# Optimization experiments

Measured on AMD Instinct MI355X. Metric: run time of the kernel, lower is better.

## Reference

```python
import math, functools
import jax, jax.numpy as jnp
from jax import lax
import numpy as np

D_MODEL = 1024
BATCH = 4
SEQ = 4096
DEPTH = 4
DEC_BATCH = 8
DEC_SEQ = 64
PAST_LEN = 1024

CHUNK = 64
Q_BLOCK = 128
HEAD_DIM = 64
D_RWKV = D_MODEL // 2
N_RWKV_HEADS = D_RWKV // HEAD_DIM
LORA_DECAY = 64
LORA_ICLR = 64
N_DIFF_HEADS = D_MODEL // (4 * HEAD_DIM)
D_DIFF = N_DIFF_HEADS * 2 * HEAD_DIM
PLE_DIM = 256
NORM_EPS = 1e-6
GN_EPS = 64e-5
SUBLN_EPS = 1e-5
NEG_INF = -1e30
SHIFT_COLS = 3 * D_RWKV + LORA_DECAY + LORA_ICLR
RWKV_SIZES = (D_RWKV, D_RWKV, D_RWKV, LORA_DECAY, LORA_ICLR)
IN_SIZES = (SHIFT_COLS, D_RWKV, D_DIFF, D_DIFF, D_DIFF, D_DIFF, D_MODEL, D_MODEL)
IN_COLS = SHIFT_COLS + D_RWKV + 4 * D_DIFF + 2 * D_MODEL


def _split_points(sizes):
    return [int(s) for s in np.cumsum(sizes)[:-1]]


def rms_norm(x, g, eps=NORM_EPS):
    xf = x.astype(jnp.float32)
    y = xf * lax.rsqrt(jnp.mean(xf * xf, axis=-1, keepdims=True) + eps)
    return (y * g.astype(jnp.float32)).astype(x.dtype)


def head_group_norm(o, g, b):
    mu = jnp.mean(o, axis=-1, keepdims=True)
    var = jnp.mean(jnp.square(o - mu), axis=-1, keepdims=True)
    hn = o.shape[-2:]
    y = (o - mu) * lax.rsqrt(var + GN_EPS)
    y = y * g.astype(jnp.float32).reshape(hn) + b.astype(jnp.float32).reshape(hn)
    return y.reshape(o.shape[:-2] + (hn[0] * hn[1],))


def alibi_slopes():
    return jnp.asarray([2.0 ** (-8.0 * (h + 1) / N_DIFF_HEADS) for h in range(N_DIFF_HEADS)], dtype=jnp.float32)


def diff_attend(q, k, v, q_pos, k_pos, lam):
    s = jnp.einsum('bqhmd,bkhmd->bhmqk', q, k).astype(jnp.float32) * (HEAD_DIM ** -0.5)
    dist = jnp.abs(q_pos[:, None] - k_pos[None, :]).astype(jnp.float32)
    bias = -alibi_slopes()[:, None, None] * dist
    allowed = (k_pos[None, :] // CHUNK) <= (q_pos[:, None] // CHUNK)
    s = jnp.where(allowed, s + bias[:, None], NEG_INF)
    p = jax.nn.softmax(s, axis=-1)
    attn = p[:, :, 0] - lam * p[:, :, 1]
    return jnp.einsum('bhqk,bkhe->bqhe', attn.astype(v.dtype), v)


def prompt_attention(q, k, v, lam):
    b, t = q.shape[:2]
    nb = t // Q_BLOCK
    pos = jnp.arange(t, dtype=jnp.int32)
    qb = jnp.moveaxis(q.reshape((b, nb, Q_BLOCK) + q.shape[2:]), 1, 0)
    pb = pos.reshape(nb, Q_BLOCK)
    ob = lax.map(lambda blk: diff_attend(blk[0], k, v, blk[1], pos, lam), (qb, pb))
    return jnp.moveaxis(ob, 0, 1).reshape((b, t) + ob.shape[3:])


def sample_attention(q, k, v, lam, k_cache, v_cache):
    past, t = k_cache.shape[1], q.shape[1]
    k_all = jnp.concatenate([k_cache.astype(k.dtype), k], axis=1)
    v_all = jnp.concatenate([v_cache.astype(v.dtype), v], axis=1)
    k_pos = jnp.arange(past + t, dtype=jnp.int32)
    return diff_attend(q, k_all, v_all, k_pos[past:], k_pos, lam)


def wkv_scan(r, w, k, v, kk, a, s0):
    def step(S, inp):
        r_t, w_t, k_t, v_t, kk_t, a_t = inp
        S = (S * w_t[:, :, None, :]
             - jnp.einsum('bhvk,bhk->bhv', S, kk_t)[..., None] * (kk_t * a_t)[:, :, None, :]
             + v_t[..., :, None] * k_t[:, :, None, :])
        return S, jnp.einsum('bhvk,bhk->bhv', S, r_t)
    xs = tuple(jnp.moveaxis(u, 1, 0) for u in (r, w, k, v, kk, a))
    s_final, o = lax.scan(step, s0, xs)
    return jnp.moveaxis(o, 0, 1), s_final


def trunk_layer(x, p_emb, lp, layer_idx, shift_prev, wkv_prev, attend):
    b, t, _ = x.shape
    f32 = jnp.float32
    h = rms_norm(x, lp['norm_g'])
    z = h @ lp['w_in']
    z_shift, gate_r, q, k, v, gate_a, mg_r, mg_a = jnp.split(z, _split_points(IN_SIZES), axis=-1)

    z_prev = jnp.concatenate([shift_prev[:, None, :].astype(z.dtype), z_shift[:, :-1]], axis=1)
    zs = z_shift + (z_prev - z_shift) * lp['shift_mu']
    r_, k_, v_, wd, ad = jnp.split(zs, _split_points(RWKV_SIZES), axis=-1)
    w_log = -jax.nn.softplus(-(lp['decay_w0'] + jnp.tanh(wd) @ lp['decay_w2']).astype(f32)) - 0.5
    decay = jnp.exp(-jnp.exp(w_log))
    a = jax.nn.sigmoid((lp['iclr_a0'] + ad @ lp['iclr_a2']).astype(f32))

    def heads(u):
        return u.astype(f32).reshape(b, t, N_RWKV_HEADS, HEAD_DIM)

    kk = heads(k_ * lp['k_k'])
    kk = kk / jnp.maximum(jnp.sqrt(jnp.sum(kk * kk, axis=-1, keepdims=True)), 1e-12)
    kf = k_.astype(f32) * (1.0 + (a - 1.0) * lp['k_a'].astype(f32))
    rh, kh, vh, ah = heads(r_), heads(kf), heads(v_), heads(a)
    o_r, wkv_new = wkv_scan(rh, heads(decay), kh, vh, kk, ah, wkv_prev.astype(f32))
    bonus = jnp.sum(rh * kh * lp['r_k'].astype(f32), axis=-1, keepdims=True) * vh
    o_r = head_group_norm(o_r, lp['lnx_g'], lp['lnx_b']) + bonus.reshape(b, t, D_RWKV)
    o_r = o_r.astype(x.dtype) * jax.nn.silu(gate_r)

    qh = rms_norm(q.reshape(b, t, N_DIFF_HEADS, 2, HEAD_DIM), lp['q_norm_g'])
    kh_a = rms_norm(k.reshape(b, t, N_DIFF_HEADS, 2, HEAD_DIM), lp['k_norm_g'])
    vh_a = v.reshape(b, t, N_DIFF_HEADS, 2 * HEAD_DIM)
    lam_init = 0.8 - 0.6 * math.exp(-0.3 * layer_idx)
    lam = (jnp.exp(jnp.sum(lp['lambda_q1'].astype(f32) * lp['lambda_k1'].astype(f32)))
           - jnp.exp(jnp.sum(lp['lambda_q2'].astype(f32) * lp['lambda_k2'].astype(f32))) + lam_init)
    o_a = attend(qh, kh_a, vh_a, lam)
    o_a = rms_norm(o_a, lp['subln_g'], SUBLN_EPS) * (1.0 - lam_init)
    o_a = o_a.reshape(b, t, D_DIFF) * jax.nn.silu(gate_a)

    u = jax.nn.sigmoid(mg_r) * (o_r @ lp['w_br_r']) + jax.nn.sigmoid(mg_a) * (o_a @ lp['w_br_a'])
    x = x + u @ lp['w_out']
    e = p_emb @ lp['ple_w']
    x = x + e * jax.nn.sigmoid(rms_norm(x, lp['ple_norm_g']) @ lp['ple_gate_w'])
    return x, kh_a, vh_a, wkv_new.astype(x.dtype), z_shift[:, -1]


def setup_inputs(seed: int = 0) -> dict:
    key = jax.random.key(seed)
    ks = iter(jax.random.split(key, 48))
    f32 = jnp.float32

    def nrm(shape, scale):
        return jax.random.normal(next(ks), shape, f32) * scale

    L = DEPTH
    return {
        'x_prompt': nrm((BATCH, SEQ, D_MODEL), 1.0),
        'x_sample': nrm((DEC_BATCH, DEC_SEQ, D_MODEL), 1.0),
        'p_prompt': nrm((DEPTH, BATCH, SEQ, PLE_DIM), 1.0),
        'p_sample': nrm((DEPTH, DEC_BATCH, DEC_SEQ, PLE_DIM), 1.0),
        'cache_k': nrm((L, DEC_BATCH, PAST_LEN, N_DIFF_HEADS, 2, HEAD_DIM), 1.0),
        'cache_v': nrm((L, DEC_BATCH, PAST_LEN, N_DIFF_HEADS, 2 * HEAD_DIM), 1.0),
        'state_wkv': nrm((L, DEC_BATCH, N_RWKV_HEADS, HEAD_DIM, HEAD_DIM), 0.5),
        'state_shift': nrm((L, DEC_BATCH, SHIFT_COLS), 1.0),
        'norm_g': 1.0 + nrm((L, D_MODEL), 0.02),
        'w_in': nrm((L, D_MODEL, IN_COLS), D_MODEL ** -0.5),
        'shift_mu': jax.random.uniform(next(ks), (L, SHIFT_COLS), f32),
        'decay_w0': jax.random.uniform(next(ks), (L, D_RWKV), f32, -3.0, 0.0),
        'decay_w2': nrm((L, LORA_DECAY, D_RWKV), 0.5 * LORA_DECAY ** -0.5),
        'iclr_a0': nrm((L, D_RWKV), 0.5),
        'iclr_a2': nrm((L, LORA_ICLR, D_RWKV), 0.5 * LORA_ICLR ** -0.5),
        'k_k': 0.85 + nrm((L, D_RWKV), 0.05),
        'k_a': 1.0 + nrm((L, D_RWKV), 0.05),
        'r_k': nrm((L, N_RWKV_HEADS, HEAD_DIM), 0.1),
        'lnx_g': 1.0 + nrm((L, D_RWKV), 0.02),
        'lnx_b': nrm((L, D_RWKV), 0.02),
        'q_norm_g': 1.0 + nrm((L, HEAD_DIM), 0.02),
        'k_norm_g': 1.0 + nrm((L, HEAD_DIM), 0.02),
        'lambda_q1': nrm((L, HEAD_DIM), 0.1),
        'lambda_k1': nrm((L, HEAD_DIM), 0.1),
        'lambda_q2': nrm((L, HEAD_DIM), 0.1),
        'lambda_k2': nrm((L, HEAD_DIM), 0.1),
        'subln_g': 1.0 + nrm((L, 2 * HEAD_DIM), 0.02),
        'w_br_r': nrm((L, D_RWKV, D_MODEL), D_RWKV ** -0.5),
        'w_br_a': nrm((L, D_DIFF, D_MODEL), D_DIFF ** -0.5),
        'w_out': nrm((L, D_MODEL, D_MODEL), D_MODEL ** -0.5),
        'ple_w': nrm((L, PLE_DIM, D_MODEL), 0.5 * PLE_DIM ** -0.5),
        'ple_gate_w': nrm((L, D_MODEL, D_MODEL), D_MODEL ** -0.5),
        'ple_norm_g': 1.0 + nrm((L, D_MODEL), 0.02),
    }


def reference(x_prompt, x_sample, p_prompt, p_sample, cache_k, cache_v, state_wkv, state_shift,
              norm_g, w_in, shift_mu, decay_w0, decay_w2, iclr_a0, iclr_a2, k_k, k_a, r_k,
              lnx_g, lnx_b, q_norm_g, k_norm_g, lambda_q1, lambda_k1, lambda_q2, lambda_k2,
              subln_g, w_br_r, w_br_a, w_out, ple_w, ple_gate_w, ple_norm_g):
    y_p, y_s = x_prompt, x_sample
    kp_l, vp_l, wp_l, sp_l, ks_l, vs_l, ws_l, ss_l = [], [], [], [], [], [], [], []
    b_p = x_prompt.shape[0]
    for i in range(DEPTH):
        lp = dict(norm_g=norm_g[i], w_in=w_in[i], shift_mu=shift_mu[i], decay_w0=decay_w0[i],
                  decay_w2=decay_w2[i], iclr_a0=iclr_a0[i], iclr_a2=iclr_a2[i], k_k=k_k[i],
                  k_a=k_a[i], r_k=r_k[i], lnx_g=lnx_g[i], lnx_b=lnx_b[i], q_norm_g=q_norm_g[i],
                  k_norm_g=k_norm_g[i], lambda_q1=lambda_q1[i], lambda_k1=lambda_k1[i],
                  lambda_q2=lambda_q2[i], lambda_k2=lambda_k2[i], subln_g=subln_g[i],
                  w_br_r=w_br_r[i], w_br_a=w_br_a[i], w_out=w_out[i], ple_w=ple_w[i],
                  ple_gate_w=ple_gate_w[i], ple_norm_g=ple_norm_g[i])
        zero_shift = jnp.zeros((b_p, SHIFT_COLS), x_prompt.dtype)
        zero_wkv = jnp.zeros((b_p, N_RWKV_HEADS, HEAD_DIM, HEAD_DIM), jnp.float32)
        y_p, kp, vp, wp, sp = trunk_layer(y_p, p_prompt[i], lp, i, zero_shift, zero_wkv, prompt_attention)
        att_s = functools.partial(sample_attention, k_cache=cache_k[i], v_cache=cache_v[i])
        y_s, ks_, vs_, ws_, ss_ = trunk_layer(y_s, p_sample[i], lp, i, state_shift[i], state_wkv[i], att_s)
        kp_l.append(kp); vp_l.append(vp); wp_l.append(wp); sp_l.append(sp)
        ks_l.append(ks_); vs_l.append(vs_); ws_l.append(ws_); ss_l.append(ss_)
    return (y_p, y_s, jnp.stack(kp_l), jnp.stack(vp_l), jnp.stack(wp_l), jnp.stack(sp_l),
            jnp.stack(ks_l), jnp.stack(vs_l), jnp.stack(ws_l), jnp.stack(ss_l))
```

## Files before the change

kernel.hip:

```cpp
#include <hip/hip_runtime.h>
#include <hip/hip_cooperative_groups.h>
#include <stdint.h>
#include <stdio.h>
namespace cg = cooperative_groups;

#ifndef MEGA
#define MEGA 1
#endif

typedef unsigned short bf16_t;
typedef short bf16x8 __attribute__((ext_vector_type(8)));
typedef short s16x4 __attribute__((ext_vector_type(4)));
typedef float f32x4 __attribute__((ext_vector_type(4)));
typedef float f32x2 __attribute__((ext_vector_type(2)));
typedef float f32x16 __attribute__((ext_vector_type(16)));
typedef unsigned u32x4 __attribute__((ext_vector_type(4)));
typedef unsigned u32x2 __attribute__((ext_vector_type(2)));
typedef __bf16 bfv2 __attribute__((ext_vector_type(2)));

#define DI __device__ __forceinline__
#define XCD_BAR_WORDS 3456
DI int tid_() { int t = threadIdx.x; asm volatile("" : "+v"(t)); return t; }

constexpr int DM = 1024, MP = 16384, MS = 512, MT = 16896, NZ = 6272, NL = 4;
constexpr int C_GR = 1664, C_Q = 2176, C_K = 2688, C_V = 3200, C_GA = 3712, C_MR = 4224, C_MA = 5248;
constexpr int SHC = 1664;
constexpr size_t O_YP = 0, O_YS = 16777216, O_KP = 17301504, O_VP = 50855936, O_WP = 84410368, O_SP = 84934656,
                 O_KS = 84961280, O_VS = 86009856, O_WS = 87058432, O_SS = 88107008;

struct Params {
  const float *xp, *xs, *pp, *ps, *ck, *cv, *swkv, *sshift;
  const float *norm_g, *w_in, *shift_mu, *decay_w0, *decay_w2, *iclr_a0, *iclr_a2, *k_k, *k_a, *r_k, *lnx_g, *lnx_b,
      *qng, *kng, *lq1, *lk1, *lq2, *lk2, *subln_g, *w_br_r, *w_br_a, *w_out, *ple_w, *ple_gate_w, *ple_norm_g;
  float* out;
  bf16_t *wt_in, *wt_brr, *wt_bra, *wt_out, *wt_ple, *wt_gate, *w2t, *a2t;
  bf16_t *hn, *z, *vtp, *vts, *kc, *vct, *o_r, *o_a;
  bf16_t *cPT, *cG, *cRT, *cOI, *cBA;
  unsigned* bar;
};

DI unsigned pk2(float a, float b) { f32x2 v = {a, b}; bfv2 r = __builtin_convertvector(v, bfv2); return __builtin_bit_cast(unsigned, r); }
DI float bf_lo(unsigned u) { return __uint_as_float(u << 16); }
DI float bf_hi(unsigned u) { return __uint_as_float(u & 0xffff0000u); }
DI float bf1(bf16_t u) { return __uint_as_float(((unsigned)u) << 16); }
DI float sigmoidf_(float x) { return 1.0f / (1.0f + __expf(-x)); }
DI float siluf_(float x) { return x / (1.0f + __expf(-x)); }

DI void tr_tile(const float* __restrict__ src, int ld_src, bf16_t* __restrict__ dst, int ld_dst, float* sm) {
  const int tid = tid_();
  const int r = tid >> 4, c4 = (tid & 15) * 4;
#pragma unroll
  for (int i = 0; i < 4; ++i) {
    const int row = r + 16 * i;
    f32x4 v = *(const f32x4*)(src + (size_t)row * ld_src + c4);
    sm[row * 65 + c4 + 0] = v[0]; sm[row * 65 + c4 + 1] = v[1]; sm[row * 65 + c4 + 2] = v[2]; sm[row * 65 + c4 + 3] = v[3];
  }
  __syncthreads();
  const int n = tid >> 2, ks = (tid & 3) * 16;
  u32x4 o0, o1;
  o0[0] = pk2(sm[(ks + 0) * 65 + n], sm[(ks + 1) * 65 + n]);   o0[1] = pk2(sm[(ks + 2) * 65 + n], sm[(ks + 3) * 65 + n]);
  o0[2] = pk2(sm[(ks + 4) * 65 + n], sm[(ks + 5) * 65 + n]);   o0[3] = pk2(sm[(ks + 6) * 65 + n], sm[(ks + 7) * 65 + n]);
  o1[0] = pk2(sm[(ks + 8) * 65 + n], sm[(ks + 9) * 65 + n]);   o1[1] = pk2(sm[(ks + 10) * 65 + n], sm[(ks + 11) * 65 + n]);
  o1[2] = pk2(sm[(ks + 12) * 65 + n], sm[(ks + 13) * 65 + n]); o1[3] = pk2(sm[(ks + 14) * 65 + n], sm[(ks + 15) * 65 + n]);
  *(u32x4*)(dst + (size_t)n * ld_dst + ks) = o0;
  *(u32x4*)(dst + (size_t)n * ld_dst + ks + 8) = o1;
  __syncthreads();
}

constexpr int WCONV_TILES = 1568 + 128 + 128 + 256 + 64 + 256 + 8 + 8;
DI void wconv_tile(const Params& p, int l, int t, float* sm) {
  const float* src; bf16_t* dst; int K, N;
  if (t < 1568) { src = p.w_in + (size_t)l * 1024 * NZ; dst = p.wt_in; K = 1024; N = NZ; }
  else if ((t -= 1568) < 128) { src = p.w_br_r + (size_t)l * 512 * 1024; dst = p.wt_brr; K = 512; N = 1024; }
  else if ((t -= 128) < 128) { src = p.w_br_a + (size_t)l * 512 * 1024; dst = p.wt_bra; K = 512; N = 1024; }
  else if ((t -= 128) < 256) { src = p.w_out + (size_t)l * 1024 * 1024; dst = p.wt_out; K = 1024; N = 1024; }
  else if ((t -= 256) < 64) { src = p.ple_w + (size_t)l * 256 * 1024; dst = p.wt_ple; K = 256; N = 1024; }
  else if ((t -= 64) < 256) { src = p.ple_gate_w + (size_t)l * 1024 * 1024; dst = p.wt_gate; K = 1024; N = 1024; }
  else if ((t -= 256) < 8) { src = p.decay_w2 + (size_t)l * 64 * 512; dst = p.w2t; K = 64; N = 512; }
  else { t -= 8; src = p.iclr_a2 + (size_t)l * 64 * 512; dst = p.a2t; K = 64; N = 512; }
  const int ntn = N / 64; const int tk = t / ntn, tn = t % ntn;
  tr_tile(src + (size_t)(tk * 64) * N + tn * 64, N, dst + (size_t)(tn * 64) * K + tk * 64, K, sm);
}

DI const float* x_row(const Params& p, int l, int r) {
  if (l == 0) return r < MP ? p.xp + (size_t)r * DM : p.xs + (size_t)(r - MP) * DM;
  return p.out + (size_t)r * DM;
}
DI void phase_norm(const Params& p, int l, bool first, char* lds) {
  const int tid = tid_(), wave = tid >> 6, lane = tid & 63;
  const float* g = (first ? p.norm_g : p.ple_norm_g) + l * DM;
  const int n_norm = MT / 4;
  const int n_items = n_norm + (first ? 2048 + WCONV_TILES : 0);
  for (int it = blockIdx.x; it < n_items; it += gridDim.x) {
    if (it < n_norm) {
      const int r = it * 4 + wave;
      const float* x = first ? x_row(p, l, r) : p.out + (size_t)r * DM;
      f32x4 v[4]; float ss = 0.f;
#pragma unroll
      for (int i = 0; i < 4; ++i) { v[i] = *(const f32x4*)(x + lane * 4 + 256 * i); ss += v[i][0] * v[i][0] + v[i][1] * v[i][1] + v[i][2] * v[i][2] + v[i][3] * v[i][3]; }
#pragma unroll
      for (int o = 32; o >= 1; o >>= 1) ss += __shfl_xor(ss, o);
      const float rstd = rsqrtf(ss * (1.0f / 1024.0f) + 1e-6f);
#pragma unroll
      for (int i = 0; i < 4; ++i) {
        const f32x4 gv = *(const f32x4*)(g + lane * 4 + 256 * i);
        u32x2 o; o[0] = pk2(v[i][0] * rstd * gv[0], v[i][1] * rstd * gv[1]); o[1] = pk2(v[i][2] * rstd * gv[2], v[i][3] * rstd * gv[3]);
        *(u32x2*)(p.hn + (size_t)r * DM + lane * 4 + 256 * i) = o;
      }
    } else if (it < n_norm + 1024) {
      const int c = it - n_norm;
      const float* src = p.ck + (size_t)l * 8 * 1024 * 512 + (size_t)c * 4096 + tid * 16;
      bf16_t* dst = p.kc + (size_t)c * 4096 + tid * 16;
      f32x4 a0 = *(const f32x4*)(src), a1 = *(const f32x4*)(src + 4), a2 = *(const f32x4*)(src + 8), a3 = *(const f32x4*)(src + 12);
      u32x4 o0, o1;
      o0[0] = pk2(a0[0], a0[1]); o0[1] = pk2(a0[2], a0[3]); o0[2] = pk2(a1[0], a1[1]); o0[3] = pk2(a1[2], a1[3]);
      o1[0] = pk2(a2[0], a2[1]); o1[1] = pk2(a2[2], a2[3]); o1[2] = pk2(a3[0], a3[1]); o1[3] = pk2(a3[2], a3[3]);
      *(u32x4*)dst = o0; *(u32x4*)(dst + 8) = o1;
    } else if (it >= n_norm + 2048) {
      wconv_tile(p, l, it - n_norm - 2048, (float*)lds);
    } else {
      const int c = it - n_norm - 1024;
      const int bh = c >> 5, tt = c & 31; const int b = bh >> 2, h = bh & 3; const int tk = tt >> 1, tn = tt & 1;
      const float* src = p.cv + (size_t)l * 8 * 1024 * 512 + ((size_t)(b * 1024 + tk * 64)) * 512 + h * 128 + tn * 64;
      bf16_t* dst = p.vct + ((size_t)(bh * 128 + tn * 64)) * 1024 + tk * 64;
      tr_tile(src, 512, dst, 1024, (float*)lds);
    }
  }
}

constexpr int GLD = 72;
template <bool A_F32>
DI void gemm_core(f32x4 (&acc)[4][4], const void* Ap, int lda, const bf16_t* Bp, int ldb, int K, char* lds) {
  bf16_t* As = (bf16_t*)lds;
  bf16_t* Bs = (bf16_t*)(lds + 2 * 128 * GLD * 2);
  const int tid = tid_(), wave = tid >> 6, lane = tid & 63;
  const int wm = wave >> 1, wn = wave & 1, l15 = lane & 15, quad = lane >> 4;
  const int nk = K / 64;
  u32x4 ra[4], rb[4];
  auto gload = [&](int kt) {
#pragma unroll
    for (int i = 0; i < 4; ++i) {
      const int c = tid + 256 * i; const int row = c >> 3, c8 = (c & 7) * 8;
      if (!A_F32) ra[i] = *(const u32x4*)((const bf16_t*)Ap + (size_t)row * lda + kt * 64 + c8);
      rb[i] = *(const u32x4*)(Bp + (size_t)row * ldb + kt * 64 + c8);
    }
  };
  auto sstore = [&](int buf, int kt) {
#pragma unroll
    for (int i = 0; i < 4; ++i) {
      const int c = tid + 256 * i; const int row = c >> 3, c8 = (c & 7) * 8;
      if (A_F32) {
        const float* a = (const float*)Ap + (size_t)row * lda + kt * 64 + c8;
        const f32x4 v0 = *(const f32x4*)a, v1 = *(const f32x4*)(a + 4);
        u32x4 t; t[0] = pk2(v0[0], v0[1]); t[1] = pk2(v0[2], v0[3]); t[2] = pk2(v1[0], v1[1]); t[3] = pk2(v1[2], v1[3]);
        *(u32x4*)(As + (buf * 128 + row) * GLD + c8) = t;
      } else {
        *(u32x4*)(As + (buf * 128 + row) * GLD + c8) = ra[i];
      }
      *(u32x4*)(Bs + (buf * 128 + row) * GLD + c8) = rb[i];
    }
  };
  gload(0); sstore(0, 0); __syncthreads();
  for (int kt = 0; kt < nk; ++kt) {
    const int buf = kt & 1;
    if (kt + 1 < nk) gload(kt + 1);
#pragma unroll
    for (int ks = 0; ks < 2; ++ks) {
      bf16x8 af[4], bfr[4];
// ... 52 lines not shown
                 "ds_read_b128 %4, %9\n\tds_read_b128 %5, %9 offset:1024\n\tds_read_b128 %6, %9 offset:2048\n\tds_read_b128 %7, %9 offset:3072\n\t"
                 "s_waitcnt lgkmcnt(0)"
                 : "=&v"(af[0]), "=&v"(af[1]), "=&v"(af[2]), "=&v"(af[3]), "=&v"(bfr[0]), "=&v"(bfr[1]), "=&v"(bfr[2]), "=&v"(bfr[3])
                 : "v"(sa + (unsigned)aoff), "v"(sa + (unsigned)boff) : "memory");
#pragma unroll
    for (int mi = 0; mi < 4; ++mi)
#pragma unroll
      for (int ni = 0; ni < 4; ++ni) acc[mi][ni] = __builtin_amdgcn_mfma_f32_16x16x32_bf16(bfr[ni], af[mi], acc[mi][ni], 0, 0, 0);
  }
  asm volatile("" ::: "memory");
  __builtin_amdgcn_s_barrier();
  asm volatile("" ::: "memory");
}
DI void zero_acc(f32x4 (&acc)[4][4]) {
#pragma unroll
  for (int i = 0; i < 4; ++i)
#pragma unroll
    for (int j = 0; j < 4; ++j) acc[i][j] = (f32x4){0.f, 0.f, 0.f, 0.f};
}

DI int xcd_tile(int r, int T) {
  const int x = blockIdx.x & 7, j = blockIdx.x >> 3, nb = gridDim.x >> 3;
  if (j >= nb) return -1;
  const int start = (int)(((long)x * T) / 8), end = (int)(((long)(x + 1) * T) / 8);
  const int g = start + r * nb + j;
  return g < end ? g : -1;
}
DI void tile_decode(int g, int nM, int nN, int& mt, int& nt) {
  const int per = 8 * nN; const int grp = g / per, idx = g - grp * per; const int gm0 = grp * 8;
  const int gsz = (nM - gm0) < 8 ? (nM - gm0) : 8;
  nt = idx / gsz; mt = gm0 + (idx - nt * gsz);
}
DI void phase_gemm_in(const Params& p, int l, char* lds) {
  const int tid = tid_(), wave = tid >> 6, lane = tid & 63;
  const int wm = wave >> 1, wn = wave & 1, l15 = lane & 15, quad = lane >> 4;
  const bf16_t* Wt = p.wt_in;
  const int NTN = 49, NTM = 132;
  for (int r = 0;; ++r) {
    const int g = xcd_tile(r, NTN * NTM); if (g < 0) break;
    int mt, nt; tile_decode(g, NTM, NTN, mt, nt);
    f32x4 acc[4][4]; zero_acc(acc);
    gemm_dma(acc, p.hn + (size_t)mt * 128 * DM, DM, Wt + (size_t)nt * 128 * DM, DM, DM, lds);
    const int colb = nt * 128 + wn * 64 + quad * 4;
    int kind;
    if (nt < 13) kind = 0; else if (nt < 17) kind = 1; else if (nt < 21) kind = 2; else if (nt < 25) kind = 3; else if (nt < 29) kind = 4; else if (nt < 33) kind = 1; else kind = 5;
#pragma unroll
    for (int mi = 0; mi < 4; ++mi) {
      const int R = mt * 128 + wm * 64 + mi * 16 + l15;
      const bool isp = R < MP; const int rs = R - MP;
      bf16_t* zrow = p.z + (size_t)R * NZ;
      if (kind == 0) {
        const bool last = isp ? ((R & 4095) == 4095) : ((rs & 63) == 63);
        float* so = isp ? p.out + O_SP + (size_t)(l * 4 + (R >> 12)) * SHC : p.out + O_SS + (size_t)(l * 8 + (rs >> 6)) * SHC;
#pragma unroll
        for (int ni = 0; ni < 4; ++ni) {
          const int c = colb + ni * 16; const f32x4 v = acc[mi][ni];
          u32x2 o; o[0] = pk2(v[0], v[1]); o[1] = pk2(v[2], v[3]); *(u32x2*)(zrow + c) = o;
          if (last) *(f32x4*)(so + c) = v;
        }
      } else if (kind == 1 || kind == 5) {
#pragma unroll
        for (int ni = 0; ni < 4; ++ni) {
          const int c = colb + ni * 16; f32x4 v = acc[mi][ni];
#pragma unroll
          for (int e = 0; e < 4; ++e) v[e] = (kind == 1) ? siluf_(v[e]) : sigmoidf_(v[e]);
          u32x2 o; o[0] = pk2(v[0], v[1]); o[1] = pk2(v[2], v[3]); *(u32x2*)(zrow + c) = o;
        }
// ... 17 lines not shown
      } else {
        float* vo = isp ? p.out + O_VP + ((size_t)l * MP + R) * 512 : p.out + O_VS + ((size_t)l * MS + rs) * 512;
#pragma unroll
        for (int ni = 0; ni < 4; ++ni) {
          const int cv = colb + ni * 16 - C_V; const f32x4 v = acc[mi][ni];
          *(f32x4*)(vo + cv) = v;
          const int h = cv >> 7, vd = cv & 127;
          if (isp) {
            bf16_t* vt = p.vtp + ((size_t)(((R >> 12) * 4 + h) * 128 + vd)) * 4096 + (R & 4095);
#pragma unroll
            for (int e = 0; e < 4; ++e) vt[(size_t)e * 4096] = (bf16_t)(pk2(v[e], 0.f) & 0xffff);
          } else {
            bf16_t* vt = p.vts + ((size_t)(((rs >> 6) * 4 + h) * 128 + vd)) * 64 + (rs & 63);
#pragma unroll
            for (int e = 0; e < 4; ++e) vt[(size_t)e * 64] = (bf16_t)(pk2(v[e], 0.f) & 0xffff);
          }
        }
      }
    }
  }
}

constexpr int NCH_P = 4096, NCH = 4224;
constexpr int XLD = 40;
DI f32x4 mm16(const bf16_t* Xrow, int ldx, const bf16_t* Yrow, int ldy, int ksteps, f32x4 acc, int l15, int quad) {
  for (int ks = 0; ks < ksteps; ++ks) {
    const bf16x8 a = *(const bf16x8*)(Xrow + l15 * ldx + ks * 32 + quad * 8);
    const bf16x8 b = *(const bf16x8*)(Yrow + l15 * ldy + ks * 32 + quad * 8);
    acc = __builtin_amdgcn_mfma_f32_16x16x32_bf16(a, b, acc, 0, 0, 0);
  }
  return acc;
}
DI void chunk_item(const Params& p, int l, int item, char* lds) {
  const int tid = tid_(), wave = tid >> 6, lane = tid & 63, l15 = lane & 15, quad = lane >> 4;
  const bool isp = item < NCH_P;
  int bh, c;
  if (isp) { bh = item >> 7; c = item & 127; } else { const int j = item - NCH_P; bh = j >> 1; c = j & 1; }
  const int b = bh >> 3, h = bh & 7;
  const int t0 = c * 32; const int row0 = (isp ? b * 4096 : MP + b * 64) + t0;
  float* s_r = (float*)lds;
  float* s_kf = s_r + 2048;
  float* s_v = s_kf + 2048;
  float* s_w = s_v + 2048;
  float* s_kk = s_w + 2048;
  float* s_bb = s_kk + 2048;
  bf16_t* s_wd = (bf16_t*)(lds + 49152);
  bf16_t* s_ad = (bf16_t*)(lds + 53760);
  float* s_bonus = (float*)(lds + 58368);
  float* s_wl = (float*)(lds + 58496);
  float* s_rhs = (float*)lds;
  bf16_t* s_A = (bf16_t*)lds;
  bf16_t* s_Bm = (bf16_t*)(lds + 4608);
  bf16_t* s_Kp = (bf16_t*)(lds + 9216);
  bf16_t* s_R = (bf16_t*)(lds + 16384);
  bf16_t* s_BmT = (bf16_t*)(lds + 20992);
  bf16_t* s_KpT = (bf16_t*)(lds + 26112);
  bf16_t* s_VmT = (bf16_t*)(lds + 31232);
  bf16_t* s_Lak = (bf16_t*)(lds + 36352);
  bf16_t* s_Mrk = (bf16_t*)(lds + 38912);
  bf16_t* s_Mrb = (bf16_t*)(lds + 41472);
  float* s_lab = (float*)(lds + 44032);
  bf16_t* s_XT = (bf16_t*)(lds + 48256);

  const int mat = wave >> 1, tt = wave & 1;
  const bf16_t* wl = (mat == 0 ? p.w2t : p.a2t) + (size_t)(h * 64) * 64;
  const float* mu = p.shift_mu + l * SHC;
  const float* w0 = p.decay_w0 + l * 512 + h * 64;
  const float* a0 = p.iclr_a0 + l * 512 + h * 64;
  const float* kkp = p.k_k + l * 512 + h * 64;
  const float* kap = p.k_a + l * 512 + h * 64;
  const float* rkp = p.r_k + l * 512 + h * 64;
  const float* lb = p.lnx_b + l * 512 + h * 64;
  const int ptok = tid >> 3, pcs = (tid & 7) * 8;
  {
    const int t = t0 + ptok; const size_t row = (size_t)(row0 + ptok);
#pragma unroll
    for (int g = 0; g < 5; ++g) {
      const int zc = (g < 3 ? g * 512 + h * 64 : 1536 + (g - 3) * 64) + pcs;
      const u32x4 cu = *(const u32x4*)(p.z + row * NZ + zc);
      float cur[8], prv[8];
#pragma unroll
      for (int e = 0; e < 4; ++e) { cur[2 * e] = bf_lo(cu[e]); cur[2 * e + 1] = bf_hi(cu[e]); }
      if (t > 0) {
        const u32x4 pu = *(const u32x4*)(p.z + (row - 1) * NZ + zc);
#pragma unroll
        for (int e = 0; e < 4; ++e) { prv[2 * e] = bf_lo(pu[e]); prv[2 * e + 1] = bf_hi(pu[e]); }
      } else if (isp) {
#pragma unroll
        for (int e = 0; e < 8; ++e) prv[e] = 0.f;
      } else {
        const float* sp = p.sshift + (size_t)(l * 8 + b) * SHC + zc;
#pragma unroll
        for (int e = 0; e < 8; ++e) prv[e] = sp[e];
      }
      float zs[8];
#pragma unroll
      for (int e = 0; e < 8; ++e) zs[e] = cur[e] + (prv[e] - cur[e]) * mu[zc + e];
      if (g < 3) {
        float* d = (g == 0 ? s_r : g == 1 ? s_kf : s_v) + ptok * 64 + pcs;
        *(f32x4*)d = (f32x4){zs[0], zs[1], zs[2], zs[3]}; *(f32x4*)(d + 4) = (f32x4){zs[4], zs[5], zs[6], zs[7]};
      } else {
        if (g == 3) {
#pragma unroll
          for (int e = 0; e < 8; ++e) { const float ex = __expf(2.f * zs[e]); zs[e] = 1.f - 2.f / (ex + 1.f); }
        }
        u32x4 o; o[0] = pk2(zs[0], zs[1]); o[1] = pk2(zs[2], zs[3]); o[2] = pk2(zs[4], zs[5]); o[3] = pk2(zs[6], zs[7]);
        *(u32x4*)((g == 3 ? s_wd : s_ad) + ptok * 72 + pcs) = o;
      }
    }
  }
  __syncthreads();
  {
    const bf16_t* At = (mat == 0 ? s_wd : s_ad);
    bf16x8 af[2];
#pragma unroll
    for (int ks = 0; ks < 2; ++ks) af[ks] = *(const bf16x8*)(At + (tt * 16 + l15) * 72 + ks * 32 + quad * 8);
#pragma unroll
    for (int ct = 0; ct < 4; ++ct) {
      f32x4 d = (f32x4){0.f, 0.f, 0.f, 0.f};
#pragma unroll
      for (int ks = 0; ks < 2; ++ks) {
        const bf16x8 wfr = *(const bf16x8*)(wl + (size_t)(ct * 16 + l15) * 64 + ks * 32 + quad * 8);
        d = __builtin_amdgcn_mfma_f32_16x16x32_bf16(wfr, af[ks], d, 0, 0, 0);
      }
      const int ch = ct * 16 + quad * 4; const int tok = tt * 16 + l15;
      f32x4 o;
      if (mat == 0) {
#pragma unroll
        for (int e = 0; e < 4; ++e) {
          const float y = -(w0[ch + e] + d[e]);
          const float sp = fmaxf(y, 0.f) + log1pf(__expf(-fabsf(y)));
          o[e] = -__expf(-sp - 0.5f);
        }
        *(f32x4*)(s_w + tok * 64 + ch) = o;
      } else {
#pragma unroll
        for (int e = 0; e < 4; ++e) o[e] = sigmoidf_(a0[ch + e] + d[e]);
        *(f32x4*)(s_bb + tok * 64 + ch) = o;
      }
    }
  }
  __syncthreads();
  float r_[8], kf[8], kk[8], bbv[8], v_[8], bon;
  {
    float k_[8], a_[8];
    *(f32x4*)&k_[0] = *(const f32x4*)(s_kf + ptok * 64 + pcs); *(f32x4*)&k_[4] = *(const f32x4*)(s_kf + ptok * 64 + pcs + 4);
    *(f32x4*)&a_[0] = *(const f32x4*)(s_bb + ptok * 64 + pcs); *(f32x4*)&a_[4] = *(const f32x4*)(s_bb + ptok * 64 + pcs + 4);
    *(f32x4*)&r_[0] = *(const f32x4*)(s_r + ptok * 64 + pcs); *(f32x4*)&r_[4] = *(const f32x4*)(s_r + ptok * 64 + pcs + 4);
    *(f32x4*)&v_[0] = *(const f32x4*)(s_v + ptok * 64 + pcs); *(f32x4*)&v_[4] = *(const f32x4*)(s_v + ptok * 64 + pcs + 4);
    float ss = 0.f; bon = 0.f;
#pragma unroll
    for (int e = 0; e < 8; ++e) {
      kk[e] = k_[e] * kkp[pcs + e]; ss += kk[e] * kk[e];
      kf[e] = k_[e] * (1.f + (a_[e] - 1.f) * kap[pcs + e]);
      bon += r_[e] * kf[e] * rkp[pcs + e];
    }
    ss += __shfl_xor(ss, 1); ss += __shfl_xor(ss, 2); ss += __shfl_xor(ss, 4);
    bon += __shfl_xor(bon, 1); bon += __shfl_xor(bon, 2); bon += __shfl_xor(bon, 4);
    const float inv = 1.0f / fmaxf(sqrtf(ss), 1e-12f);
#pragma unroll
    for (int e = 0; e < 8; ++e) { kk[e] *= inv; bbv[e] = kk[e] * a_[e]; }
  }
  if (tid < 64) {
    float run = 0.f;
// ... 21 lines not shown
    o[0] = pk2(av[0], av[1]); o[1] = pk2(av[2], av[3]); o[2] = pk2(av[4], av[5]); o[3] = pk2(av[6], av[7]); *(u32x4*)(s_A + ptok * 72 + pcs) = o;
    o[0] = pk2(bm[0], bm[1]); o[1] = pk2(bm[2], bm[3]); o[2] = pk2(bm[4], bm[5]); o[3] = pk2(bm[6], bm[7]); *(u32x4*)(s_Bm + ptok * 72 + pcs) = o;
#pragma unroll
    for (int e = 0; e < 4; ++e) { s_BmT[(pcs + 2 * e) * XLD + ptok] = (bf16_t)(o[e] & 0xffff); s_BmT[(pcs + 2 * e + 1) * XLD + ptok] = (bf16_t)(o[e] >> 16); }
    o[0] = pk2(kp[0], kp[1]); o[1] = pk2(kp[2], kp[3]); o[2] = pk2(kp[4], kp[5]); o[3] = pk2(kp[6], kp[7]); *(u32x4*)(s_Kp + ptok * 72 + pcs) = o;
#pragma unroll
    for (int e = 0; e < 4; ++e) { s_KpT[(pcs + 2 * e) * XLD + ptok] = (bf16_t)(o[e] & 0xffff); s_KpT[(pcs + 2 * e + 1) * XLD + ptok] = (bf16_t)(o[e] >> 16); }
    o[0] = pk2(rr[0], rr[1]); o[1] = pk2(rr[2], rr[3]); o[2] = pk2(rr[4], rr[5]); o[3] = pk2(rr[6], rr[7]); *(u32x4*)(s_R + ptok * 72 + pcs) = o;
    o[0] = pk2(v_[0], v_[1]); o[1] = pk2(v_[2], v_[3]); o[2] = pk2(v_[4], v_[5]); o[3] = pk2(v_[6], v_[7]);
#pragma unroll
    for (int e = 0; e < 4; ++e) { s_VmT[(pcs + 2 * e) * XLD + ptok] = (bf16_t)(o[e] & 0xffff); s_VmT[(pcs + 2 * e + 1) * XLD + ptok] = (bf16_t)(o[e] >> 16); }
    u32x4 ob;
    ob[0] = pk2(lb[pcs + 0] + bon * v_[0], lb[pcs + 1] + bon * v_[1]); ob[1] = pk2(lb[pcs + 2] + bon * v_[2], lb[pcs + 3] + bon * v_[3]);
    ob[2] = pk2(lb[pcs + 4] + bon * v_[4], lb[pcs + 5] + bon * v_[5]); ob[3] = pk2(lb[pcs + 6] + bon * v_[6], lb[pcs + 7] + bon * v_[7]);
    *(u32x4*)(p.cBA + ((size_t)item * 32 + ptok) * 64 + pcs) = ob;
  }
  __syncthreads();
  {
    const bf16_t* X = (wave < 2) ? s_A : s_R;
    const bf16_t* Y = (wave == 0 || wave == 3) ? s_Bm : s_Kp;
    const bool strict = wave < 2;
#pragma unroll
    for (int ti = 0; ti < 2; ++ti)
#pragma unroll
      for (int ii = 0; ii < 2; ++ii) {
        f32x4 d = (f32x4){0.f, 0.f, 0.f, 0.f};
        if (ii <= ti) d = mm16(X + ti * 16 * 72, 72, Y + ii * 16 * 72, 72, 2, d, l15, quad);
        const int i = ii * 16 + l15;
#pragma unroll
        for (int e = 0; e < 4; ++e) {
          const int t = ti * 16 + quad * 4 + e;
          const bool keep = strict ? (i < t) : (i <= t);
          const float val = keep ? d[e] : 0.f;
          if (wave == 0) s_lab[t * 33 + i] = val;
          else { bf16_t* dst = (wave == 1 ? s_Lak : wave == 2 ? s_Mrk : s_Mrb); dst[t * XLD + i] = (bf16_t)(pk2(val, 0.f) & 0xffff); }
        }
      }
  }
  const u32x4 acap = *(const u32x4*)(s_A + ptok * 72 + pcs);
  __syncthreads();
  {
    float* d = s_rhs + ptok * 128 + pcs;
    *(f32x4*)d = (f32x4){bf_lo(acap[0]), bf_hi(acap[0]), bf_lo(acap[1]), bf_hi(acap[1])};
    *(f32x4*)(d + 4) = (f32x4){bf_lo(acap[2]), bf_hi(acap[2]), bf_lo(acap[3]), bf_hi(acap[3])};
  }
  {
    const int ti = wave & 1;
#pragma unroll
    for (int vv = 0; vv < 2; ++vv) {
      const int vi = (wave >> 1) * 2 + vv;
      f32x4 d = (f32x4){0.f, 0.f, 0.f, 0.f};
      d = mm16(s_Lak + ti * 16 * XLD, XLD, s_VmT + vi * 16 * XLD, XLD, 1, d, l15, quad);
#pragma unroll
      for (int e = 0; e < 4; ++e) s_rhs[(ti * 16 + quad * 4 + e) * 128 + 64 + vi * 16 + l15] = d[e];
    }
  }
  __syncthreads();
  if (tid < 128) {
    float x[32];
#pragma unroll
    for (int t = 0; t < 32; ++t) {
      float a = s_rhs[t * 128 + tid];
#pragma unroll
      for (int i = 0; i < t; ++i) a -= s_lab[t * 33 + i] * x[i];
      x[t] = a;
    }
#pragma unroll
    for (int q4 = 0; q4 < 4; ++q4) {
      u32x4 o; o[0] = pk2(x[8 * q4], x[8 * q4 + 1]); o[1] = pk2(x[8 * q4 + 2], x[8 * q4 + 3]); o[2] = pk2(x[8 * q4 + 4], x[8 * q4 + 5]); o[3] = pk2(x[8 * q4 + 6], x[8 * q4 + 7]);
      *(u32x4*)(s_XT + tid * XLD + q4 * 8) = o;
    }
  }
  __syncthreads();
  {
    const f32x4 z4 = (f32x4){0.f, 0.f, 0.f, 0.f};
    bf16_t* gPT = p.cPT + (size_t)item * 4096;
    const float wl_c = s_wl[wave * 16 + l15];
#pragma unroll
    for (int k1t = 0; k1t < 4; ++k1t) {
      f32x4 d = mm16(s_XT + k1t * 16 * XLD, XLD, s_BmT + wave * 16 * XLD, XLD, 1, z4, l15, quad);
      const int k2 = wave * 16 + l15, k1 = k1t * 16 + quad * 4;
      float o[4];
#pragma unroll
      for (int e = 0; e < 4; ++e) o[e] = ((k1 + e == k2 ? 1.f : 0.f) - d[e]) * wl_c;
      u32x2 ov; ov[0] = pk2(o[0], o[1]); ov[1] = pk2(o[2], o[3]);
      *(u32x2*)(gPT + k2 * 64 + k1) = ov;
    }
    bf16_t* gG = p.cG + (size_t)item * 4096;
#pragma unroll
    for (int k2t = 0; k2t < 4; ++k2t) {
      const f32x4 d1 = mm16(s_KpT + k2t * 16 * XLD, XLD, s_VmT + wave * 16 * XLD, XLD, 1, z4, l15, quad);
      const f32x4 d2 = mm16(s_BmT + k2t * 16 * XLD, XLD, s_XT + (64 + wave * 16) * XLD, XLD, 1, z4, l15, quad);
      const int k2 = k2t * 16 + quad * 4, v = wave * 16 + l15;
      const f32x4 wv = *(const f32x4*)(s_wl + k2);
      u32x2 ov; ov[0] = pk2((d1[0] - d2[0]) * wv[0], (d1[1] - d2[1]) * wv[1]); ov[1] = pk2((d1[2] - d2[2]) * wv[2], (d1[3] - d2[3]) * wv[3]);
      *(u32x2*)(gG + v * 64 + k2) = ov;
    }
    bf16_t* gRT = p.cRT + (size_t)item * 2048;
    bf16_t* gOI = p.cOI + (size_t)item * 2048;
#pragma unroll
    for (int ti = 0; ti < 2; ++ti) {
      const f32x4 d = mm16(s_XT + wave * 16 * XLD, XLD, s_Mrb + ti * 16 * XLD, XLD, 1, z4, l15, quad);
      const int t = ti * 16 + l15, k = wave * 16 + quad * 4;
      const u32x2 rv = *(const u32x2*)(s_R + t * 72 + k);
      u32x2 ov; ov[0] = pk2(bf_lo(rv[0]) - d[0], bf_hi(rv[0]) - d[1]); ov[1] = pk2(bf_lo(rv[1]) - d[2], bf_hi(rv[1]) - d[3]);
      *(u32x2*)(gRT + t * 64 + k) = ov;
      const f32x4 e1 = mm16(s_VmT + wave * 16 * XLD, XLD, s_Mrk + ti * 16 * XLD, XLD, 1, z4, l15, quad);
      const f32x4 e2 = mm16(s_XT + (64 + wave * 16) * XLD, XLD, s_Mrb + ti * 16 * XLD, XLD, 1, z4, l15, quad);
      u32x2 oo; oo[0] = pk2(e1[0] - e2[0], e1[1] - e2[1]); oo[1] = pk2(e1[2] - e2[2], e1[3] - e2[3]);
      *(u32x2*)(gOI + t * 64 + k) = oo;
    }
  }
  __syncthreads();
}

DI void rec_item(const Params& p, int l, int item, char* lds) {
  const int tid = tid_(), wave = tid >> 6, lane = tid & 63, l15 = lane & 15, quad = lane >> 4;
  const bool isp = item < 32;
  const int bh = isp ? item : item - 32; const int b = bh >> 3, h = bh & 7;
  const int nch = isp ? 128 : 2; const int cid0 = isp ? bh * 128 : NCH_P + bh * 2;
  const int row0 = isp ? b * 4096 : MP + b * 64;
  bf16_t* Sb = (bf16_t*)lds;
  {
    const int v = wave * 16 + l15;
    f32x4 a0[4];
    if (isp) {
#pragma unroll
      for (int nk = 0; nk < 4; ++nk) a0[nk] = (f32x4){0.f, 0.f, 0.f, 0.f};
    } else {
      const float* sp = p.swkv + (((size_t)(l * 8 + b) * 8 + h) * 64 + v) * 64;
#pragma unroll
      for (int nk = 0; nk < 4; ++nk) a0[nk] = *(const f32x4*)(sp + nk * 16 + quad * 4);
    }
#pragma unroll
    for (int nk = 0; nk < 4; ++nk) { u32x2 o; o[0] = pk2(a0[nk][0], a0[nk][1]); o[1] = pk2(a0[nk][2], a0[nk][3]); *(u32x2*)(Sb + v * 72 + nk * 16 + quad * 4) = o; }
  }
  __syncthreads();
  const int nmain = nch - 2;
  if (wave < 2) {
    struct PS { bf16x8 pt[4][2]; u32x2 gv[2][4]; };
    auto ldp = [&](PS& s, int c) {
      const int cc = c < nch ? c : nch - 1;
      const size_t cid = (size_t)(cid0 + cc);
      const bf16_t* gPT = p.cPT + cid * 4096; const bf16_t* gG = p.cG + cid * 4096;
#pragma unroll
      for (int nk = 0; nk < 4; ++nk) {
#pragma unroll
        for (int ks = 0; ks < 2; ++ks) s.pt[nk][ks] = *(const bf16x8*)(gPT + (nk * 16 + l15) * 64 + ks * 32 + quad * 8);
#pragma unroll
        for (int v2 = 0; v2 < 2; ++v2) s.gv[v2][nk] = *(const u32x2*)(gG + ((wave * 2 + v2) * 16 + l15) * 64 + nk * 16 + quad * 4);
// ... 79 lines not shown
      for (int vt = 0; vt < 4; ++vt)
#pragma unroll
        for (int e = 0; e < 4; ++e) { const float d = ao[vt][e] - mean; vr += d * d; }
      vr += __shfl_xor(vr, 16); vr += __shfl_xor(vr, 32);
      const float rstd = rsqrtf(vr * (1.0f / 64.0f) + 64e-5f);
#pragma unroll
      for (int vt = 0; vt < 4; ++vt) {
        const int vv = vt * 16 + quad * 4;
        const f32x4 g4 = lgv[vt];
        const float y0 = ((ao[vt][0] - mean) * rstd * g4[0] + bf_lo(s.ba[vt][0])) * bf_lo(s.gt[vt][0]);
        const float y1 = ((ao[vt][1] - mean) * rstd * g4[1] + bf_hi(s.ba[vt][0])) * bf_hi(s.gt[vt][0]);
        const float y2 = ((ao[vt][2] - mean) * rstd * g4[2] + bf_lo(s.ba[vt][1])) * bf_lo(s.gt[vt][1]);
        const float y3 = ((ao[vt][3] - mean) * rstd * g4[3] + bf_hi(s.ba[vt][1])) * bf_hi(s.gt[vt][1]);
        u32x2 ov; ov[0] = pk2(y0, y1); ov[1] = pk2(y2, y3);
        *(u32x2*)(p.o_r + row * 512 + h * 64 + vv) = ov;
      }
      ldc(s, c + 3);
      asm volatile("s_waitcnt lgkmcnt(0)" ::: "memory"); __builtin_amdgcn_s_barrier(); asm volatile("" ::: "memory");
    };
    CS s0, s1, s2;
    ldc(s0, 0); ldc(s1, 1); ldc(s2, 2);
#pragma unroll 1
    for (int c = 0; c < nmain; c += 3) { step(s0, c); step(s1, c + 1); step(s2, c + 2); }
    step(s0, nmain); step(s1, nmain + 1);
  }
  __syncthreads();
}
DI void phase_chunk(const Params& p, int l, char* lds) {
  for (int it = blockIdx.x; it < NCH; it += gridDim.x) chunk_item(p, l, it, lds);
}

constexpr int ALD = 72;
DI void attn_item(const Params& p, int l, int item, char* lds) {
  const int tid = tid_(), wave = tid >> 6, lane = tid & 63;
  const int m = wave & 1, qh = wave >> 1, q = lane & 31, hh = lane >> 5;
  bf16_t* Ks = (bf16_t*)lds;
  bf16_t* Vs = Ks + 2 * 64 * ALD;
  float* xb = (float*)lds;
  bool samp; int b, h, nch, qrow0, qpos0;
  if (item < 32) { samp = true; b = item >> 2; h = item & 3; nch = 17; qrow0 = MP + b * 64; qpos0 = 1024; }
  else { samp = false; const int a = item - 32; const int qc = 63 - (a >> 4); const int bh = a & 15; b = bh >> 2; h = bh & 3; nch = qc + 1; qrow0 = b * 4096 + qc * 64; qpos0 = qc * 64; }
  bf16x8 qf[4];
  {
    const bf16_t* qp = p.z + (size_t)(qrow0 + qh * 32 + q) * NZ + C_Q + h * 128 + m * 64;
#pragma unroll
    for (int ks = 0; ks < 4; ++ks) qf[ks] = *(const bf16x8*)(qp + ks * 16 + hh * 8);
  }
  const float slope = exp2f(-2.0f * (float)(h + 1));
  const float LOG2E = 1.4426950408889634f;
  const float c1 = 0.125f * LOG2E, sl2 = slope * LOG2E;
  const float qposf = (float)(qpos0 + qh * 32 + q);
  f32x16 O[4];
#pragma unroll
  for (int i = 0; i < 4; ++i)
#pragma unroll
    for (int e = 0; e < 16; ++e) O[i][e] = 0.f;
  float mrun = -1e30f, lrun = 0.f;
  u32x4 rk[4], rv[4];
  auto gload = [&](int j) {
    const bf16_t* kb; size_t kld; const bf16_t* vb; size_t vld;
    if (!samp) { kb = p.z + (size_t)(b * 4096 + j * 64) * NZ + C_K + h * 128; kld = NZ; vb = p.vtp + (size_t)((b * 4 + h) * 128) * 4096 + j * 64; vld = 4096; }
    else if (j < 16) { kb = p.kc + (size_t)(b * 1024 + j * 64) * 512 + h * 128; kld = 512; vb = p.vct + (size_t)((b * 4 + h) * 128) * 1024 + j * 64; vld = 1024; }
    else { kb = p.z + (size_t)(MP + b * 64) * NZ + C_K + h * 128; kld = NZ; vb = p.vts + (size_t)((b * 4 + h) * 128) * 64; vld = 64; }
#pragma unroll
    for (int i = 0; i < 4; ++i) {
      const int c = tid + 256 * i;
      const int mm = c >> 9, key = (c >> 3) & 63, d8 = (c & 7) * 8;
// ... 107 lines not shown
#pragma unroll
    for (int vt = 0; vt < 4; ++vt)
#pragma unroll
      for (int e4 = 0; e4 < 4; ++e4) {
        const int vd = vt * 32 + 8 * e4 + 4 * hh;
        const u32x2 gu = *(const u32x2*)(p.z + row * NZ + C_GA + h * 128 + vd);
        const f32x4 gv = *(const f32x4*)(sg + vd);
        const float y0 = O[vt][4 * e4 + 0] * rstd * gv[0] * bf_lo(gu[0]);
        const float y1 = O[vt][4 * e4 + 1] * rstd * gv[1] * bf_hi(gu[0]);
        const float y2 = O[vt][4 * e4 + 2] * rstd * gv[2] * bf_lo(gu[1]);
        const float y3 = O[vt][4 * e4 + 3] * rstd * gv[3] * bf_hi(gu[1]);
        u32x2 ov; ov[0] = pk2(y0, y1); ov[1] = pk2(y2, y3);
        *(u32x2*)(p.o_a + row * 512 + h * 128 + vd) = ov;
      }
  }
  __syncthreads();
}

DI void phase_mix(const Params& p, int l, char* lds) {
  __shared__ int s_next;
  if (blockIdx.x < 96) rec_item(p, l, blockIdx.x, lds);
  unsigned* ctr = p.bar + XCD_BAR_WORDS + 64 * l;
  for (;;) {
    __syncthreads();
    if (threadIdx.x == 0) s_next = (int)atomicAdd(ctr, 1u);
    __syncthreads();
    const int it = s_next;
    if (it >= 1056) break;
    attn_item(p, l, it, lds);
  }
}

DI void phase_merge(const Params& p, int l, char* lds) {
  const int tid = tid_(), wave = tid >> 6, lane = tid & 63;
  const int wm = wave >> 1, wn = wave & 1, l15 = lane & 15, quad = lane >> 4;
  for (int r = 0;; ++r) {
    const int g = xcd_tile(r, 132 * 8); if (g < 0) break;
    int mt, nt; tile_decode(g, 132, 8, mt, nt);
    f32x4 a1[4][4]; zero_acc(a1);
    gemm_dma(a1, p.o_r + (size_t)mt * 128 * 512, 512, p.wt_brr + (size_t)nt * 128 * 512, 512, 512, lds);
    u32x2 pk[4][4];
#pragma unroll
    for (int mi = 0; mi < 4; ++mi) {
      const int R = mt * 128 + wm * 64 + mi * 16 + l15;
#pragma unroll
      for (int ni = 0; ni < 4; ++ni) {
        const int c = nt * 128 + wn * 64 + ni * 16 + quad * 4;
        const u32x2 g1 = *(const u32x2*)(p.z + (size_t)R * NZ + C_MR + c);
        const f32x4 v1 = a1[mi][ni];
        pk[mi][ni][0] = pk2(bf_lo(g1[0]) * v1[0], bf_hi(g1[0]) * v1[1]);
        pk[mi][ni][1] = pk2(bf_lo(g1[1]) * v1[2], bf_hi(g1[1]) * v1[3]);
      }
    }
    zero_acc(a1);
    gemm_dma(a1, p.o_a + (size_t)mt * 128 * 512, 512, p.wt_bra + (size_t)nt * 128 * 512, 512, 512, lds);
#pragma unroll
    for (int mi = 0; mi < 4; ++mi) {
      const int R = mt * 128 + wm * 64 + mi * 16 + l15;
#pragma unroll
      for (int ni = 0; ni < 4; ++ni) {
        const int c = nt * 128 + wn * 64 + ni * 16 + quad * 4;
        const u32x2 g2 = *(const u32x2*)(p.z + (size_t)R * NZ + C_MA + c);
        const f32x4 v2 = a1[mi][ni]; const u32x2 u1 = pk[mi][ni];
        u32x2 o;
        o[0] = pk2(bf_lo(u1[0]) + bf_lo(g2[0]) * v2[0], bf_hi(u1[0]) + bf_hi(g2[0]) * v2[1]);
        o[1] = pk2(bf_lo(u1[1]) + bf_lo(g2[1]) * v2[2], bf_hi(u1[1]) + bf_hi(g2[1]) * v2[3]);
        *(u32x2*)(p.hn + (size_t)R * DM + c) = o;
      }
    }
  }
}
DI void phase_out(const Params& p, int l, char* lds) {
  const int tid = tid_(), wave = tid >> 6, lane = tid & 63;
  const int wm = wave >> 1, wn = wave & 1, l15 = lane & 15, quad = lane >> 4;
  for (int r = 0;; ++r) {
    const int g = xcd_tile(r, 132 * 8); if (g < 0) break;
    int mt, nt; tile_decode(g, 132, 8, mt, nt);
    f32x4 acc[4][4]; zero_acc(acc);
    gemm_dma(acc, p.hn + (size_t)mt * 128 * DM, DM, p.wt_out + (size_t)nt * 128 * DM, DM, DM, lds);
#pragma unroll
    for (int mi = 0; mi < 4; ++mi) {
      const int R = mt * 128 + wm * 64 + mi * 16 + l15;
      const float* xr = x_row(p, l, R);
#pragma unroll
      for (int ni = 0; ni < 4; ++ni) {
        const int c = nt * 128 + wn * 64 + ni * 16 + quad * 4;
        const f32x4 xv = *(const f32x4*)(xr + c);
        *(f32x4*)(p.out + (size_t)R * DM + c) = xv + acc[mi][ni];
      }
    }
  }
}
DI void phase_ple(const Params& p, int l, char* lds) {
  const int tid = tid_(), wave = tid >> 6, lane = tid & 63;
  const int wm = wave >> 1, wn = wave & 1, l15 = lane & 15, quad = lane >> 4;
  for (int r = 0;; ++r) {
    const int g = xcd_tile(r, 132 * 8); if (g < 0) break;
    int mt, nt; tile_decode(g, 132, 8, mt, nt);
    f32x4 a1[4][4]; zero_acc(a1);
    gemm_dma(a1, p.hn + (size_t)mt * 128 * DM, DM, p.wt_gate + (size_t)nt * 128 * DM, DM, DM, lds);
    u32x2 pk[4][4];
#pragma unroll
    for (int mi = 0; mi < 4; ++mi)
#pragma unroll
      for (int ni = 0; ni < 4; ++ni) { const f32x4 v = a1[mi][ni]; pk[mi][ni][0] = pk2(sigmoidf_(v[0]), sigmoidf_(v[1])); pk[mi][ni][1] = pk2(sigmoidf_(v[2]), sigmoidf_(v[3])); }
    zero_acc(a1);
    const int r0 = mt * 128;
    const float* pa = r0 < MP ? p.pp + ((size_t)l * MP + r0) * 256 : p.ps + ((size_t)l * MS + (r0 - MP)) * 256;
    gemm_core<true>(a1, pa, 256, p.wt_ple + (size_t)nt * 128 * 256, 256, 256, lds);
#pragma unroll
    for (int mi = 0; mi < 4; ++mi) {
      const int R = mt * 128 + wm * 64 + mi * 16 + l15;
#pragma unroll
      for (int ni = 0; ni < 4; ++ni) {
        const int c = nt * 128 + wn * 64 + ni * 16 + quad * 4;
        float* xo = p.out + (size_t)R * DM + c;
        const f32x4 xv = *(const f32x4*)xo; const f32x4 e = a1[mi][ni]; const u32x2 g = pk[mi][ni];
        f32x4 o;
        o[0] = xv[0] + e[0] * bf_lo(g[0]); o[1] = xv[1] + e[1] * bf_hi(g[0]);
        o[2] = xv[2] + e[2] * bf_lo(g[1]); o[3] = xv[3] + e[3] * bf_hi(g[1]);
        *(f32x4*)xo = o;
      }
    }
  }
}


// ... 163 lines not shown
```

Before: 5.092 ms.

## Use fast rcp intrinsics, uniform wave ids, and vectorized column triangular solve

```diff
diff --git a/kernel.hip b/kernel.hip
--- a/kernel.hip
+++ b/kernel.hip
@@ -43,8 +43,8 @@
 DI float bf_lo(unsigned u) { return __uint_as_float(u << 16); }
 DI float bf_hi(unsigned u) { return __uint_as_float(u & 0xffff0000u); }
 DI float bf1(bf16_t u) { return __uint_as_float(((unsigned)u) << 16); }
-DI float sigmoidf_(float x) { return 1.0f / (1.0f + __expf(-x)); }
-DI float siluf_(float x) { return x / (1.0f + __expf(-x)); }
+DI float sigmoidf_(float x) { return __builtin_amdgcn_rcpf(1.0f + __expf(-x)); }
+DI float siluf_(float x) { return x * __builtin_amdgcn_rcpf(1.0f + __expf(-x)); }
 
 DI void tr_tile(const float* __restrict__ src, int ld_src, bf16_t* __restrict__ dst, int ld_dst, float* sm) {
   const int tid = tid_();
@@ -87,7 +87,7 @@
   return p.out + (size_t)r * DM;
 }
 DI void phase_norm(const Params& p, int l, bool first, char* lds) {
-  const int tid = tid_(), wave = tid >> 6, lane = tid & 63;
+  const int tid = tid_(), wave = __builtin_amdgcn_readfirstlane(tid >> 6), lane = tid & 63;
   const float* g = (first ? p.norm_g : p.ple_norm_g) + l * DM;
   const int n_norm = MT / 4;
   const int n_items = n_norm + (first ? 2048 + WCONV_TILES : 0);
@@ -133,7 +133,7 @@
 DI void gemm_core(f32x4 (&acc)[4][4], const void* Ap, int lda, const bf16_t* Bp, int ldb, int K, char* lds) {
   bf16_t* As = (bf16_t*)lds;
   bf16_t* Bs = (bf16_t*)(lds + 2 * 128 * GLD * 2);
-  const int tid = tid_(), wave = tid >> 6, lane = tid & 63;
+  const int tid = tid_(), wave = __builtin_amdgcn_readfirstlane(tid >> 6), lane = tid & 63;
   const int wm = wave >> 1, wn = wave & 1, l15 = lane & 15, quad = lane >> 4;
   const int nk = K / 64;
   u32x4 ra[4], rb[4];
@@ -252,7 +252,7 @@
   nt = idx / gsz; mt = gm0 + (idx - nt * gsz);
 }
 DI void phase_gemm_in(const Params& p, int l, char* lds) {
-  const int tid = tid_(), wave = tid >> 6, lane = tid & 63;
+  const int tid = tid_(), wave = __builtin_amdgcn_readfirstlane(tid >> 6), lane = tid & 63;
   const int wm = wave >> 1, wn = wave & 1, l15 = lane & 15, quad = lane >> 4;
   const bf16_t* Wt = p.wt_in;
   const int NTN = 49, NTM = 132;
@@ -336,7 +336,7 @@
   return acc;
 }
 DI void chunk_item(const Params& p, int l, int item, char* lds) {
-  const int tid = tid_(), wave = tid >> 6, lane = tid & 63, l15 = lane & 15, quad = lane >> 4;
+  const int tid = tid_(), wave = __builtin_amdgcn_readfirstlane(tid >> 6), lane = tid & 63, l15 = lane & 15, quad = lane >> 4;
   const bool isp = item < NCH_P;
   int bh, c;
   if (isp) { bh = item >> 7; c = item & 127; } else { const int j = item - NCH_P; bh = j >> 1; c = j & 1; }
@@ -351,7 +351,7 @@
   bf16_t* s_wd = (bf16_t*)(lds + 49152);
   bf16_t* s_ad = (bf16_t*)(lds + 53760);
   float* s_bonus = (float*)(lds + 58368);
-  float* s_wl = (float*)(lds + 58496);
+  float* s_wl = (float*)(lds + 58880);
   float* s_rhs = (float*)lds;
   bf16_t* s_A = (bf16_t*)lds;
   bf16_t* s_Bm = (bf16_t*)(lds + 4608);
@@ -363,8 +363,8 @@
   bf16_t* s_Lak = (bf16_t*)(lds + 36352);
   bf16_t* s_Mrk = (bf16_t*)(lds + 38912);
   bf16_t* s_Mrb = (bf16_t*)(lds + 41472);
-  float* s_lab = (float*)(lds + 44032);
-  bf16_t* s_XT = (bf16_t*)(lds + 48256);
+  float* s_labT = (float*)(lds + 44032);
+  bf16_t* s_XT = (bf16_t*)(lds + 48640);
 
   const int mat = wave >> 1, tt = wave & 1;
   const bf16_t* wl = (mat == 0 ? p.w2t : p.a2t) + (size_t)(h * 64) * 64;
@@ -406,7 +406,7 @@
       } else {
         if (g == 3) {
 #pragma unroll
-          for (int e = 0; e < 8; ++e) { const float ex = __expf(2.f * zs[e]); zs[e] = 1.f - 2.f / (ex + 1.f); }
+          for (int e = 0; e < 8; ++e) { const float ex = __expf(2.f * zs[e]); zs[e] = 1.f - 2.f * __builtin_amdgcn_rcpf(ex + 1.f); }
         }
         u32x4 o; o[0] = pk2(zs[0], zs[1]); o[1] = pk2(zs[2], zs[3]); o[2] = pk2(zs[4], zs[5]); o[3] = pk2(zs[6], zs[7]);
         *(u32x4*)((g == 3 ? s_wd : s_ad) + ptok * 72 + pcs) = o;
@@ -433,7 +433,7 @@
 #pragma unroll
         for (int e = 0; e < 4; ++e) {
           const float y = -(w0[ch + e] + d[e]);
-          const float sp = fmaxf(y, 0.f) + log1pf(__expf(-fabsf(y)));
+          const float sp = fmaxf(y, 0.f) + __logf(1.0f + __expf(-fabsf(y)));
           o[e] = -__expf(-sp - 0.5f);
         }
         *(f32x4*)(s_w + tok * 64 + ch) = o;
@@ -521,7 +521,7 @@
           const int t = ti * 16 + quad * 4 + e;
           const bool keep = strict ? (i < t) : (i <= t);
           const float val = keep ? d[e] : 0.f;
-          if (wave == 0) s_lab[t * 33 + i] = val;
+          if (wave == 0) s_labT[i * 36 + t] = val;
           else { bf16_t* dst = (wave == 1 ? s_Lak : wave == 2 ? s_Mrk : s_Mrb); dst[t * XLD + i] = (bf16_t)(pk2(val, 0.f) & 0xffff); }
         }
       }
@@ -548,11 +548,16 @@
   if (tid < 128) {
     float x[32];
 #pragma unroll
-    for (int t = 0; t < 32; ++t) {
-      float a = s_rhs[t * 128 + tid];
-#pragma unroll
-      for (int i = 0; i < t; ++i) a -= s_lab[t * 33 + i] * x[i];
-      x[t] = a;
+    for (int t = 0; t < 32; ++t) x[t] = s_rhs[t * 128 + tid];
+#pragma unroll
+    for (int i = 0; i < 31; ++i) {
+      const float xi = x[i];
+#pragma unroll
+      for (int t4 = ((i + 1) >> 2); t4 < 8; ++t4) {
+        const f32x4 lv = *(const f32x4*)(s_labT + i * 36 + t4 * 4);
+#pragma unroll
+        for (int e = 0; e < 4; ++e) { const int t = t4 * 4 + e; if (t > i) x[t] -= lv[e] * xi; }
+      }
     }
 #pragma unroll
     for (int q4 = 0; q4 < 4; ++q4) {
@@ -604,7 +609,7 @@
 }
 
 DI void rec_item(const Params& p, int l, int item, char* lds) {
-  const int tid = tid_(), wave = tid >> 6, lane = tid & 63, l15 = lane & 15, quad = lane >> 4;
+  const int tid = tid_(), wave = __builtin_amdgcn_readfirstlane(tid >> 6), lane = tid & 63, l15 = lane & 15, quad = lane >> 4;
   const bool isp = item < 32;
   const int bh = isp ? item : item - 32; const int b = bh >> 3, h = bh & 7;
   const int nch = isp ? 128 : 2; const int cid0 = isp ? bh * 128 : NCH_P + bh * 2;
@@ -750,7 +755,7 @@
 
 constexpr int ALD = 72;
 DI void attn_item(const Params& p, int l, int item, char* lds) {
-  const int tid = tid_(), wave = tid >> 6, lane = tid & 63;
+  const int tid = tid_(), wave = __builtin_amdgcn_readfirstlane(tid >> 6), lane = tid & 63;
   const int m = wave & 1, qh = wave >> 1, q = lane & 31, hh = lane >> 5;
   bf16_t* Ks = (bf16_t*)lds;
   bf16_t* Vs = Ks + 2 * 64 * ALD;
@@ -924,7 +929,7 @@
 }
 
 DI void phase_merge(const Params& p, int l, char* lds) {
-  const int tid = tid_(), wave = tid >> 6, lane = tid & 63;
+  const int tid = tid_(), wave = __builtin_amdgcn_readfirstlane(tid >> 6), lane = tid & 63;
   const int wm = wave >> 1, wn = wave & 1, l15 = lane & 15, quad = lane >> 4;
   for (int r = 0;; ++r) {
     const int g = xcd_tile(r, 132 * 8); if (g < 0) break;
@@ -963,7 +968,7 @@
   }
 }
 DI void phase_out(const Params& p, int l, char* lds) {
-  const int tid = tid_(), wave = tid >> 6, lane = tid & 63;
+  const int tid = tid_(), wave = __builtin_amdgcn_readfirstlane(tid >> 6), lane = tid & 63;
   const int wm = wave >> 1, wn = wave & 1, l15 = lane & 15, quad = lane >> 4;
   for (int r = 0;; ++r) {
     const int g = xcd_tile(r, 132 * 8); if (g < 0) break;
@@ -984,7 +989,7 @@
   }
 }
 DI void phase_ple(const Params& p, int l, char* lds) {
-  const int tid = tid_(), wave = tid >> 6, lane = tid & 63;
+  const int tid = tid_(), wave = __builtin_amdgcn_readfirstlane(tid >> 6), lane = tid & 63;
   const int wm = wave >> 1, wn = wave & 1, l15 = lane & 15, quad = lane >> 4;
   for (int r = 0;; ++r) {
     const int g = xcd_tile(r, 132 * 8); if (g < 0) break;
```

New measurement: 4.877 ms. -4.2%, faster.
